# Kernel tuning notes

Hardware: AMD Instinct MI355X
Metric: run time of the kernel (lower is better)

## Reference

```python
"""One inference step of a 2-layer interleaved hybrid decoder (RG-LRU / S5), prompt and sample groups.

Trunk: layer i uses token mixer (i mod 2): 0 -> RG-LRU recurrent block (Griffin/Hawk), 1 -> grouped MIMO
complex-diagonal S5 layer. Every layer: x += post_norm(mixer(pre_norm(x))); x += post_norm(swiglu(pre_norm(x))).
16 learned meta tokens are prepended to each prompt sequence and dropped from y_prompt.

Inputs:
  x_prompt       (BATCH, SEQ, D_MODEL)
  x_sample       (DEC_BATCH, DEC_SEQ, D_MODEL)
  state_lru_h    (N_LRU_LAYERS, DEC_BATCH, D_RNN)              RG-LRU hidden state
  state_lru_conv (N_LRU_LAYERS, DEC_BATCH, CONV_W-1, D_RNN)     last 3 conv-input rows
  state_s5_re    (N_S5_LAYERS, DEC_BATCH, S5_GROUPS, S5_STATE)  Re of S5 state
  state_s5_im    (N_S5_LAYERS, DEC_BATCH, S5_GROUPS, S5_STATE)  Im of S5 state
  followed by the weights.
Output tuple:
  (y_prompt (BATCH, SEQ, D_MODEL), y_sample (DEC_BATCH, DEC_SEQ, D_MODEL),
   new_lru_h_prompt (N_LRU_LAYERS, BATCH, D_RNN), new_lru_conv_prompt (N_LRU_LAYERS, BATCH, CONV_W-1, D_RNN),
   new_s5_re_prompt (N_S5_LAYERS, BATCH, S5_GROUPS, S5_STATE), new_s5_im_prompt (same),
   new_lru_h_sample (N_LRU_LAYERS, DEC_BATCH, D_RNN), new_lru_conv_sample (N_LRU_LAYERS, DEC_BATCH, CONV_W-1, D_RNN),
   new_s5_re_sample (N_S5_LAYERS, DEC_BATCH, S5_GROUPS, S5_STATE), new_s5_im_sample (same))
"""
import math
import jax, jax.numpy as jnp
from jax import lax

D_MODEL = 1024
BATCH = 8
SEQ = 2048
DEPTH = 2
DEC_BATCH = 128
DEC_SEQ = 1

N_MIXERS = 2
N_META = 16
RMS_EPS = 1e-6
D_RNN = -(-4 * D_MODEL // (3 * 128)) * 128
LRU_BLOCKS = 16
LRU_BW = D_RNN // LRU_BLOCKS
CONV_W = 4
LRU_C = 8.0
S5_GROUP = 16
S5_GROUPS = D_MODEL // S5_GROUP
S5_STATE = 64
CHUNK = 128
D_FF = -(-8 * D_MODEL // (3 * 256)) * 256
N_LRU_LAYERS = (DEPTH + N_MIXERS - 1) // N_MIXERS
N_S5_LAYERS = DEPTH // N_MIXERS


def rms_norm(x, g):
    xf = x.astype(jnp.float32)
    y = xf * lax.rsqrt(jnp.mean(xf * xf, axis=-1, keepdims=True) + RMS_EPS)
    return (y * g.astype(jnp.float32)).astype(x.dtype)


def swiglu(x, w_in, w_out):
    gate, up = jnp.split(x @ w_in, 2, axis=-1)
    return (jax.nn.silu(gate) * up) @ w_out


def causal_conv(x, buf, w, b):
    T = x.shape[1]
    xp = jnp.concatenate([buf.astype(x.dtype), x], axis=1)
    y = b + sum(w[k] * xp[:, k:k + T] for k in range(CONV_W))
    return y, xp[:, T:]


def lru_scan(a, b, h0):
    def step(h, ab):
        a_t, b_t = ab
        h = a_t * h + b_t
        return h, h
    h_last, hs = lax.scan(step, h0, (a.swapaxes(0, 1), b.swapaxes(0, 1)))
    return h_last, hs.swapaxes(0, 1)


def rglru_mixer(xn, h0, conv0, w_in, w_conv, b_conv, w_a, b_a, w_x, b_x, lam, w_out):
    B, T, _ = xn.shape
    xb, gb = jnp.split(xn @ w_in, 2, axis=-1)
    xc, conv_new = causal_conv(xb, conv0, w_conv, b_conv)
    xblk = xc.reshape(B, T, LRU_BLOCKS, LRU_BW)
    r = jax.nn.sigmoid(jnp.einsum('bthi,hij->bthj', xblk, w_a).reshape(B, T, D_RNN) + b_a)
    ig = jax.nn.sigmoid(jnp.einsum('bthi,hij->bthj', xblk, w_x).reshape(B, T, D_RNN) + b_x)
    log_a = -LRU_C * r.astype(jnp.float32) * jax.nn.softplus(-lam.astype(jnp.float32))
    a = jnp.exp(log_a)
    b = jnp.sqrt(-jnp.expm1(2.0 * log_a)) * (ig * xc).astype(jnp.float32)
    h_last, hs = lru_scan(a, b, h0.astype(jnp.float32))
    out = (hs.astype(xn.dtype) * jax.nn.gelu(gb)) @ w_out
    return out, h_last, conv_new


def _combine(e1, e2):
    a1, b1 = e1
    a2, b2 = e2
    return a1 * a2, a2 * b1 + b2


def s5_block(h0, u, abar, bbar, c):
    bu = jnp.einsum('btgc,gpc->btgp', u.astype(jnp.complex64), bbar)
    a = jnp.broadcast_to(abar, bu.shape)
    a_cum, h_loc = lax.associative_scan(_combine, (a, bu), axis=1)
    h = h_loc + a_cum * h0[:, None]
    y = jnp.real(jnp.einsum('gcp,btgp->btgc', c, h))
    return h[:, -1], y


def s5_mixer(xn, h0_re, h0_im, lead, lam_re, lam_im, log_dt, b_re, b_im, c_re, c_im, d_skip, w_out):
    B, T, D = xn.shape
    f32 = jnp.float32
    A = lax.complex(lam_re.astype(f32), lam_im.astype(f32))
    dt = jnp.exp(log_dt.astype(f32))[:, None]
    abar = jnp.exp(dt * A)
    bbar = ((abar - 1.0) / A)[:, :, None] * lax.complex(b_re.astype(f32), b_im.astype(f32))
    c = lax.complex(c_re.astype(f32), c_im.astype(f32))
    u = xn.astype(f32).reshape(B, T, S5_GROUPS, S5_GROUP)
    h0 = lax.complex(h0_re.astype(f32), h0_im.astype(f32))
    h, y_lead = s5_block(h0, u[:, :lead], abar, bbar, c)
    ys = [y_lead]
    n_rest = (T - lead) // CHUNK
    if n_rest > 0:
        u_rest = u[:, lead:].reshape(B, n_rest, CHUNK, S5_GROUPS, S5_GROUP).swapaxes(0, 1)
        h, y_rest = lax.scan(lambda hc, uc: s5_block(hc, uc, abar, bbar, c), h, u_rest)
        ys.append(y_rest.swapaxes(0, 1).reshape(B, T - lead, S5_GROUPS, S5_GROUP))
    y = jnp.concatenate(ys, axis=1).reshape(B, T, D) + d_skip.astype(f32) * xn.astype(f32)
    z = jax.nn.gelu(y).astype(xn.dtype)
    za, zb = jnp.split(z @ w_out, 2, axis=-1)
    return za * jax.nn.sigmoid(zb), jnp.real(h), jnp.imag(h)


def setup_inputs(seed: int = 0) -> dict:
    key = jax.random.key(seed)
    ks = jax.random.split(key, 32)
    nrm = jax.random.normal
    f32 = jnp.float32
    L1, L2 = N_LRU_LAYERS, N_S5_LAYERS
    a0 = jax.random.uniform(ks[14], (L1, D_RNN), f32, 0.9, 0.999)
    n_idx = jnp.arange(S5_STATE, dtype=f32)
    return {
        'x_prompt': nrm(ks[0], (BATCH, SEQ, D_MODEL), f32),
        'x_sample': nrm(ks[1], (DEC_BATCH, DEC_SEQ, D_MODEL), f32),
        'state_lru_h': 0.5 * nrm(ks[2], (L1, DEC_BATCH, D_RNN), f32),
        'state_lru_conv': nrm(ks[3], (L1, DEC_BATCH, CONV_W - 1, D_RNN), f32),
        'state_s5_re': 0.5 * nrm(ks[4], (L2, DEC_BATCH, S5_GROUPS, S5_STATE), f32),
        'state_s5_im': 0.5 * nrm(ks[5], (L2, DEC_BATCH, S5_GROUPS, S5_STATE), f32),
        'meta_tokens': nrm(ks[6], (N_META, D_MODEL), f32),
        'norm_gains': 1.0 + 0.1 * nrm(ks[7], (DEPTH, 4, D_MODEL), f32),
        'lru_w_in': nrm(ks[8], (L1, D_MODEL, 2 * D_RNN), f32) * D_MODEL ** -0.5,
        'lru_w_conv': nrm(ks[9], (L1, CONV_W, D_RNN), f32) * CONV_W ** -0.5,
        'lru_b_conv': 0.01 * nrm(ks[10], (L1, D_RNN), f32),
        'lru_w_a': nrm(ks[11], (L1, LRU_BLOCKS, LRU_BW, LRU_BW), f32) * LRU_BW ** -0.5,
        'lru_b_a': 0.1 * nrm(ks[12], (L1, D_RNN), f32),
        'lru_w_x': nrm(ks[13], (L1, LRU_BLOCKS, LRU_BW, LRU_BW), f32) * LRU_BW ** -0.5,
        'lru_b_x': 0.1 * nrm(ks[15], (L1, D_RNN), f32),
        'lru_lambda': jnp.log(a0) - jnp.log1p(-a0),
        'lru_w_out': nrm(ks[16], (L1, D_RNN, D_MODEL), f32) * D_RNN ** -0.5,
        's5_lambda_re': -0.5 + 0.01 * nrm(ks[17], (L2, S5_GROUPS, S5_STATE), f32),
        's5_lambda_im': math.pi * n_idx + 0.01 * nrm(ks[18], (L2, S5_GROUPS, S5_STATE), f32),
        's5_log_dt': jax.random.uniform(ks[19], (L2, S5_GROUPS), f32, math.log(0.001), math.log(0.1)),
        's5_b_re': nrm(ks[20], (L2, S5_GROUPS, S5_STATE, S5_GROUP), f32) * (2 * S5_GROUP) ** -0.5,
        's5_b_im': nrm(ks[21], (L2, S5_GROUPS, S5_STATE, S5_GROUP), f32) * (2 * S5_GROUP) ** -0.5,
        's5_c_re': nrm(ks[22], (L2, S5_GROUPS, S5_GROUP, S5_STATE), f32) * S5_STATE ** -0.5,
        's5_c_im': nrm(ks[23], (L2, S5_GROUPS, S5_GROUP, S5_STATE), f32) * S5_STATE ** -0.5,
        's5_d': nrm(ks[24], (L2, D_MODEL), f32),
        's5_w_out': nrm(ks[25], (L2, D_MODEL, 2 * D_MODEL), f32) * D_MODEL ** -0.5,
        'ffn_w_in': nrm(ks[26], (DEPTH, D_MODEL, 2 * D_FF), f32) * D_MODEL ** -0.5,
        'ffn_w_out': nrm(ks[27], (DEPTH, D_FF, D_MODEL), f32) * D_FF ** -0.5,
    }


def reference(x_prompt, x_sample, state_lru_h, state_lru_conv, state_s5_re, state_s5_im,
              meta_tokens, norm_gains, lru_w_in, lru_w_conv, lru_b_conv, lru_w_a, lru_b_a,
              lru_w_x, lru_b_x, lru_lambda, lru_w_out, s5_lambda_re, s5_lambda_im, s5_log_dt,
              s5_b_re, s5_b_im, s5_c_re, s5_c_im, s5_d, s5_w_out, ffn_w_in, ffn_w_out):
    Bp = x_prompt.shape[0]
    x_p = jnp.concatenate(
        [jnp.broadcast_to(meta_tokens.astype(x_prompt.dtype)[None], (Bp, N_META, D_MODEL)), x_prompt], axis=1)
    x_s = x_sample
    lru_h_p, lru_cv_p, s5_re_p, s5_im_p = [], [], [], []
    lru_h_s, lru_cv_s, s5_re_s, s5_im_s = [], [], [], []
    for i in range(DEPTH):
        g = norm_gains[i]
        j = i // N_MIXERS
        xn_p = rms_norm(x_p, g[0])
        xn_s = rms_norm(x_s, g[0])
        if i % N_MIXERS == 0:
            prm = (lru_w_in[j], lru_w_conv[j], lru_b_conv[j], lru_w_a[j], lru_b_a[j],
                   lru_w_x[j], lru_b_x[j], lru_lambda[j], lru_w_out[j])
            m_p, h_p, cv_p = rglru_mixer(xn_p, jnp.zeros((Bp, D_RNN), jnp.float32),
                                         jnp.zeros((Bp, CONV_W - 1, D_RNN), x_p.dtype), *prm)
            m_s, h_s, cv_s = rglru_mixer(xn_s, state_lru_h[j], state_lru_conv[j], *prm)
            lru_h_p.append(h_p); lru_cv_p.append(cv_p)
            lru_h_s.append(h_s); lru_cv_s.append(cv_s)
        else:
            prm = (s5_lambda_re[j], s5_lambda_im[j], s5_log_dt[j], s5_b_re[j], s5_b_im[j],
                   s5_c_re[j], s5_c_im[j], s5_d[j], s5_w_out[j])
            zeros_state = jnp.zeros((Bp, S5_GROUPS, S5_STATE), jnp.float32)
            m_p, re_p, im_p = s5_mixer(xn_p, zeros_state, zeros_state, N_META, *prm)
            m_s, re_s, im_s = s5_mixer(xn_s, state_s5_re[j], state_s5_im[j], x_s.shape[1], *prm)
            s5_re_p.append(re_p); s5_im_p.append(im_p)
            s5_re_s.append(re_s); s5_im_s.append(im_s)
        x_p = x_p + rms_norm(m_p, g[1])
        x_s = x_s + rms_norm(m_s, g[1])
        x_p = x_p + rms_norm(swiglu(rms_norm(x_p, g[2]), ffn_w_in[i], ffn_w_out[i]), g[3])
        x_s = x_s + rms_norm(swiglu(rms_norm(x_s, g[2]), ffn_w_in[i], ffn_w_out[i]), g[3])
    y_prompt = x_p[:, N_META:]
    y_sample = x_s
    new_lru_h_prompt = jnp.stack(lru_h_p)
    new_lru_conv_prompt = jnp.stack(lru_cv_p)
    new_s5_re_prompt = jnp.stack(s5_re_p)
    new_s5_im_prompt = jnp.stack(s5_im_p)
    new_lru_h_sample = jnp.stack(lru_h_s)
    new_lru_conv_sample = jnp.stack(lru_cv_s)
    new_s5_re_sample = jnp.stack(s5_re_s)
    new_s5_im_sample = jnp.stack(s5_im_s)
    return (y_prompt, y_sample, new_lru_h_prompt, new_lru_conv_prompt, new_s5_re_prompt, new_s5_im_prompt,
            new_lru_h_sample, new_lru_conv_sample, new_s5_re_sample, new_s5_im_sample)
```

## Files before the change

kernel.hip:

```cpp
#include <hip/hip_runtime.h>
#include <cstdio>
#include <cstdint>
namespace pg8 {
#define PG8_LAS __attribute__((address_space(3)))
typedef unsigned short bf16_t;
typedef short bf16x8 __attribute__((ext_vector_type(8)));
typedef float f32x4 __attribute__((ext_vector_type(4)));
typedef unsigned u32x4 __attribute__((ext_vector_type(4)));
constexpr int BM = 256, BK = 64, HALF = 128, HTB = HALF * BK * 2  , STAGE_BYTES = 8 * HTB, NXCD = 8, WGM = 8;

__host__ __device__ __forceinline__ int lds_byte(int r, int c) { const int st = (r >> 4) * 2 + (c >> 5), rr = r & 15, cc = c & 31, ob = rr * 64 + cc * 2; return st * 1024 + (ob ^ (((ob >> 9) & 1) << 5)); }
__host__ __device__ __forceinline__ void stage_rc(int b, int& R, int& C) { const int st = b / 1024, sb = b % 1024, swz = sb ^ (((sb >> 9) & 1) << 5); R = (st >> 1) * 16 + swz / 64; C = (st & 1) * 32 + (swz % 64) / 2; }
__host__ __device__ __forceinline__ int perm32(int rho) { const int n = rho >> 4, i = rho & 15; return 8 * (i >> 2) + 4 * n + (i & 3); }

struct Unit { int pm, pn, koff, ks; };
struct Gemm { const bf16_t* A; const bf16_t* Bt; int M, N, K, ld; };

struct StaticOrder {
    int nM, nN, nwg, G, c;
    __host__ __device__ void init(int M, int N, int G_, int c_) { nM = M / BM; nN = N / BM; nwg = nM * nN; G = G_; c = c_; }
    __host__ __device__ bool next(int i, Unit& u) const {
        const long L = (long)i * G + c; if (L >= nwg) return false;
        int wgid = (int)L; { const int q = nwg / NXCD, r = nwg % NXCD, xcd = wgid % NXCD, off = wgid / NXCD; wgid = (xcd < r ? xcd * (q + 1) : r * (q + 1) + (xcd - r) * q) + off; }
        const int nig = WGM * nN, gid = wgid / nig, fm = gid * WGM, gsz = (nM - fm) < WGM ? (nM - fm) : WGM;
// ... 552 lines not shown
            GAS v2u* o8 = (GAS v2u*)(XN + (size_t)r * D) + lane;
#pragma unroll
            for (int j = 0; j < 4; ++j) o8[64 * j] = o[j];
        }
    }
}

constexpr int L2_XB = 0, L2_XCA = 23552, L2_XCF = 50176, L2_AGG = 101376, L2_CW = 107520;
typedef float f32x2 __attribute__((ext_vector_type(2)));

__device__ __forceinline__ void lru2_block(const Ctx& C) {
    const int b = C.vcu >> 5, h = (C.vcu >> 1) & 15, half = C.vcu & 1;
    const int tid = C.tid, lane = C.lane, w = C.wave, fr = lane & 15, fq = lane >> 4, ch0 = 88 * h;
    LAS bf16* XB = (LAS bf16*)(C.lds + RING_OFF + L2_XB); LAS bf16* XCA = (LAS bf16*)(C.lds + RING_OFF + L2_XCA); LAS float* XCF = (LAS float*)(C.lds + RING_OFF + L2_XCF);
    LAS f32x2* AGG = (LAS f32x2*)(C.lds + RING_OFF + L2_AGG); LAS float* CW = (LAS float*)(C.lds + RING_OFF + L2_CW);
    const bf16* XG = (const bf16*)(C.ws + WS_R1); bf16* A2 = (bf16*)(C.ws + WS_R2);
    float ba[3], bx[3], c1[3]; int chg[3], cll[3]; bool valid[3]; bf16x8 bA[3][3], bX[3][3];
    { const bf16* WG = (const bf16*)(C.ws + WS_WGT);
#pragma unroll
      for (int nt = 0; nt < 3; ++nt) { const int cl = 48 * half + 16 * nt + fr; valid[nt] = cl < 88; cll[nt] = cl < 88 ? cl : 87; chg[nt] = ch0 + cll[nt];
          ba[nt] = C.in[I_LBA][chg[nt]]; bx[nt] = C.in[I_LBX][chg[nt]]; c1[nt] = -8.0f * 1.442695041f * log1pf(expf(-C.in[I_LLAM][chg[nt]]));
#pragma unroll
          for (int ks = 0; ks < 3; ++ks) { bA[nt][ks] = *(const GAS bf16x8*)(WG + ((size_t)(h * 2 + 0) * 96 + cl) * 96 + ks * 32 + fq * 8);
              bX[nt][ks] = *(const GAS bf16x8*)(WG + ((size_t)(h * 2 + 1) * 96 + cl) * 96 + ks * 32 + fq * 8); } } }
    __syncthreads();
    for (int e = tid; e < 5 * 96; e += 512) { const int k = e / 96, i = e % 96; float v = 0.f;
        if (i < 88) v = (k < 4) ? C.in[I_LWCONV][k * DR + ch0 + i] : C.in[I_LBCONV][ch0 + i];
        CW[e] = v; }
    for (int e = tid; e < 128 * 16; e += 512) XCA[(e >> 4) * 104 + 88 + (e & 15)] = 0;
#define LRU_ROW(t) (((t) < NMETA) ? (size_t)(R_META + (t)) : (size_t)b * SEQ + (size_t)((t) - NMETA))
#define LRU_LOAD(c, pf) do { _Pragma("unroll") for (int q = 0; q < 3; ++q) { const int e = tid + 512 * q; (pf)[q] = (v4u){0u, 0u, 0u, 0u}; \
        if (e < 131 * 11) { const int rr = e / 11, pc = e % 11, t = 128 * (c) - 3 + rr; if (t >= 0 && t < NMETA + SEQ) (pf)[q] = *(const GAS v4u*)(XG + LRU_ROW(t) * 2816 + ch0 + pc * 8); } } } while (0)
#define LRU_PUT(pf) do { _Pragma("unroll") for (int q = 0; q < 3; ++q) { const int e = tid + 512 * q; if (e < 131 * 11) { const int rr = e / 11, pc = e % 11; *(LAS v4u*)(XB + rr * 88 + pc * 8) = (pf)[q]; } } } while (0)
    { v4u pf[3]; LRU_LOAD(0, pf); LRU_PUT(pf); }
    __syncthreads();
    float hc[3] = {0.f, 0.f, 0.f};
    for (int c = 0; c < 17; ++c) {
        const int nvw = (c < 16) ? 8 : 1;
        v4u pf[3];
        if (c < 16) LRU_LOAD(c + 1, pf);
#pragma unroll
        for (int q = 0; q < 3; ++q) { const int e = tid + 512 * q;
            if (e < 11 * 128) { const int pc = e >> 7, tl = e & 127; float acc[8];
                { const f32x4 b0 = *(const LAS f32x4*)(CW + 4 * 96 + pc * 8), b1 = *(const LAS f32x4*)(CW + 4 * 96 + pc * 8 + 4);
                  acc[0] = b0.x; acc[1] = b0.y; acc[2] = b0.z; acc[3] = b0.w; acc[4] = b1.x; acc[5] = b1.y; acc[6] = b1.z; acc[7] = b1.w; }
#pragma unroll
                for (int k = 0; k < 4; ++k) { const v4u xv = *(const LAS v4u*)(XB + (tl + k) * 88 + pc * 8);
                    const f32x4 w0 = *(const LAS f32x4*)(CW + k * 96 + pc * 8), w1 = *(const LAS f32x4*)(CW + k * 96 + pc * 8 + 4);
                    acc[0] += w0.x * bflo(xv.x); acc[1] += w0.y * bfhi(xv.x); acc[2] += w0.z * bflo(xv.y); acc[3] += w0.w * bfhi(xv.y);
                    acc[4] += w1.x * bflo(xv.z); acc[5] += w1.y * bfhi(xv.z); acc[6] += w1.z * bflo(xv.w); acc[7] += w1.w * bfhi(xv.w); }
                v4u o; o.x = pk2(acc[0], acc[1]); o.y = pk2(acc[2], acc[3]); o.z = pk2(acc[4], acc[5]); o.w = pk2(acc[6], acc[7]);
                *(LAS v4u*)(XCA + tl * 104 + pc * 8) = o;
                *(LAS f32x4*)(XCF + tl * 100 + pc * 8) = (f32x4){acc[0], acc[1], acc[2], acc[3]}; *(LAS f32x4*)(XCF + tl * 100 + pc * 8 + 4) = (f32x4){acc[4], acc[5], acc[6], acc[7]}; } }
        __syncthreads();
        float A_[3][4], B_[3][4], cA[3], cB[3], gg[3][4];
        {
            bf16x8 a[3];
#pragma unroll
            for (int ks = 0; ks < 3; ++ks) a[ks] = *(const LAS bf16x8*)(XCA + (16 * w + fr) * 104 + ks * 32 + fq * 8);
#pragma unroll
            for (int nt = 0; nt < 3; ++nt) {
                if (w < nvw) {
#pragma unroll
                    for (int j = 0; j < 4; ++j) { const int t = 128 * c + 16 * w + 4 * fq + j; gg[nt][j] = bf2f(XG[LRU_ROW(t) * 2816 + DR + chg[nt]]); } }
                f32x4 accR = {0.f, 0.f, 0.f, 0.f}, accI = {0.f, 0.f, 0.f, 0.f};
#pragma unroll
                for (int ks = 0; ks < 3; ++ks) { accR = __builtin_amdgcn_mfma_f32_16x16x32_bf16(a[ks], bA[nt][ks], accR, 0, 0, 0);
                    accI = __builtin_amdgcn_mfma_f32_16x16x32_bf16(a[ks], bX[nt][ks], accI, 0, 0, 0); }
                float av[4], bv[4];
#pragma unroll
                for (int j = 0; j < 4; ++j) { const float xc = XCF[(16 * w + 4 * fq + j) * 100 + cll[nt]];
                    const float r = sigmoid_f(accR[j] + ba[nt]), ig = sigmoid_f(accI[j] + bx[nt]);
                    const float aa = __builtin_amdgcn_exp2f(c1[nt] * r);
                    const float om = __builtin_fmaf(-aa, aa, 1.0f);
                    av[j] = aa; bv[j] = __builtin_amdgcn_sqrtf(om > 0.f ? om : 0.f) * (ig * xc); }
                A_[nt][0] = av[0]; B_[nt][0] = bv[0];
#pragma unroll
                for (int j = 1; j < 4; ++j) { A_[nt][j] = av[j] * A_[nt][j - 1]; B_[nt][j] = av[j] * B_[nt][j - 1] + bv[j]; }
                const float tA = A_[nt][3], tB = B_[nt][3];
                const float gA0 = __shfl(tA, fr), gB0 = __shfl(tB, fr), gA1 = __shfl(tA, fr + 16), gB1 = __shfl(tB, fr + 16);
                const float gA2 = __shfl(tA, fr + 32), gB2 = __shfl(tB, fr + 32), gA3 = __shfl(tA, fr + 48), gB3 = __shfl(tB, fr + 48);
                const float c2A = gA1 * gA0, c2B = gA1 * gB0 + gB1, c3A = gA2 * c2A, c3B = gA2 * c2B + gB2;
                float tilA = gA3 * c3A, tilB = gA3 * c3B + gB3;
                cA[nt] = fq == 0 ? 1.f : (fq == 1 ? gA0 : (fq == 2 ? c2A : c3A)); cB[nt] = fq == 0 ? 0.f : (fq == 1 ? gB0 : (fq == 2 ? c2B : c3B));
                if (w >= nvw) { tilA = 1.f; tilB = 0.f; }
                if (fq == 0) AGG[((c & 1) * 8 + w) * 48 + nt * 16 + fr] = (f32x2){tilA, tilB};
            }
        }
        __syncthreads();
#pragma unroll
        for (int nt = 0; nt < 3; ++nt) { float hcur = hc[nt], hst = hc[nt];
#pragma unroll
            for (int ww = 0; ww < 8; ++ww) { const f32x2 ag = AGG[((c & 1) * 8 + ww) * 48 + nt * 16 + fr]; if (ww == w) hst = hcur; hcur = ag.y + ag.x * hcur; }
            hc[nt] = hcur;
            if (w < nvw) { const float hb = cB[nt] + cA[nt] * hst;
#pragma unroll
                for (int j = 0; j < 4; ++j) { const float hj = B_[nt][j] + A_[nt][j] * hb; const int t = 128 * c + 16 * w + 4 * fq + j;
                    if (valid[nt] && (b == 0 || t >= NMETA)) A2[LRU_ROW(t) * DR + chg[nt]] = (bf16)f2bf(hj * gg[nt][j]); } } }
        if (c < 16) LRU_PUT(pf);
        __syncthreads();
    }
    if (w == 0 && fq == 0) {
#pragma unroll
        for (int nt = 0; nt < 3; ++nt) if (valid[nt]) C.out[O_LHP + (size_t)b * DR + chg[nt]] = hc[nt]; }
    if (tid < 3 * 48) { const int k = tid / 48, cl = 48 * half + tid % 48;
        if (cl < 88) C.out[O_LCP + ((size_t)b * 3 + k) * DR + ch0 + cl] = bf2f(XG[((size_t)b * SEQ + (SEQ - 3 + k)) * 2816 + ch0 + cl]); }
    if (b == 0) {
        const float* cs = C.in[I_LC]; const float* h0 = C.in[I_LH];
#pragma unroll
        for (int q = 0; q < 3; ++q) { const int e = tid + 512 * q;
            if (e < 11 * 128) { const int pc = e >> 7, i = e & 127, c8 = ch0 + pc * 8; float acc[8], xs[4][8];
                { const v4u xv = *(const GAS v4u*)(XG + (size_t)(R_SMP + i) * 2816 + c8);
                  xs[3][0] = bflo(xv.x); xs[3][1] = bfhi(xv.x); xs[3][2] = bflo(xv.y); xs[3][3] = bfhi(xv.y); xs[3][4] = bflo(xv.z); xs[3][5] = bfhi(xv.z); xs[3][6] = bflo(xv.w); xs[3][7] = bfhi(xv.w); }
#pragma unroll
                for (int k = 0; k < 3; ++k) { const f32x4 s0 = *(const GAS f32x4*)(cs + ((size_t)i * 3 + k) * DR + c8), s1 = *(const GAS f32x4*)(cs + ((size_t)i * 3 + k) * DR + c8 + 4);
                    xs[k][0] = s0.x; xs[k][1] = s0.y; xs[k][2] = s0.z; xs[k][3] = s0.w; xs[k][4] = s1.x; xs[k][5] = s1.y; xs[k][6] = s1.z; xs[k][7] = s1.w; }
#pragma unroll
                for (int u = 0; u < 8; ++u) { acc[u] = CW[4 * 96 + pc * 8 + u];
#pragma unroll
                    for (int k = 0; k < 4; ++k) acc[u] += CW[k * 96 + pc * 8 + u] * xs[k][u]; }
                v4u o; o.x = pk2(acc[0], acc[1]); o.y = pk2(acc[2], acc[3]); o.z = pk2(acc[4], acc[5]); o.w = pk2(acc[6], acc[7]);
                *(LAS v4u*)(XCA + i * 104 + pc * 8) = o;
                *(LAS f32x4*)(XCF + i * 100 + pc * 8) = (f32x4){acc[0], acc[1], acc[2], acc[3]}; *(LAS f32x4*)(XCF + i * 100 + pc * 8 + 4) = (f32x4){acc[4], acc[5], acc[6], acc[7]};
                if (half == 0) {
#pragma unroll
                    for (int k = 0; k < 3; ++k) { float* op = C.out + O_LCS + ((size_t)i * 3 + k) * DR + c8;
                        *(GAS f32x4*)op = (f32x4){xs[k + 1][0], xs[k + 1][1], xs[k + 1][2], xs[k + 1][3]}; *(GAS f32x4*)(op + 4) = (f32x4){xs[k + 1][4], xs[k + 1][5], xs[k + 1][6], xs[k + 1][7]}; } } } }
        __syncthreads();
        bf16x8 a[3];
#pragma unroll
        for (int ks = 0; ks < 3; ++ks) a[ks] = *(const LAS bf16x8*)(XCA + (16 * w + fr) * 104 + ks * 32 + fq * 8);
#pragma unroll
        for (int nt = 0; nt < 3; ++nt) {
            f32x4 accR = {0.f, 0.f, 0.f, 0.f}, accI = {0.f, 0.f, 0.f, 0.f};
#pragma unroll
            for (int ks = 0; ks < 3; ++ks) { accR = __builtin_amdgcn_mfma_f32_16x16x32_bf16(a[ks], bA[nt][ks], accR, 0, 0, 0);
                accI = __builtin_amdgcn_mfma_f32_16x16x32_bf16(a[ks], bX[nt][ks], accI, 0, 0, 0); }
#pragma unroll
            for (int j = 0; j < 4; ++j) { const int i = 16 * w + 4 * fq + j; const float xc = XCF[i * 100 + cll[nt]];
                const float r = sigmoid_f(accR[j] + ba[nt]), ig = sigmoid_f(accI[j] + bx[nt]);
                const float aa = __builtin_amdgcn_exp2f(c1[nt] * r);
                const float om = __builtin_fmaf(-aa, aa, 1.0f);
                const float bb = __builtin_amdgcn_sqrtf(om > 0.f ? om : 0.f) * (ig * xc);
                const float hn = aa * h0[(size_t)i * DR + chg[nt]] + bb;
                const float g1 = bf2f(XG[(size_t)(R_SMP + i) * 2816 + DR + chg[nt]]);
                if (valid[nt]) { A2[(size_t)(R_SMP + i) * DR + chg[nt]] = (bf16)f2bf(hn * g1); C.out[O_LHS + (size_t)i * DR + chg[nt]] = hn; } }
        }
    }
#undef LRU_ROW
#undef LRU_LOAD
#undef LRU_PUT
}

constexpr int S5_EB = 0, S5_HB = 76032;
__device__ __forceinline__ void s5_item(const Ctx& C, int it) {
    const int tid = C.tid, lane = C.lane, wave = C.wave, fr = lane & 15, fq = lane >> 4;
    const bool smp = it >= 512; const int g = smp ? it - 512 : (it & 63), b = smp ? 0 : (it >> 6);
    const int rb0 = smp ? 1032 : b * 129, nrow = smp ? 128 : 129, nm = smp ? 8 : 9;
    LAS float* EB = (LAS float*)(C.lds + RING_OFF + S5_EB); LAS bf16* HB = (LAS bf16*)(C.lds + RING_OFF + S5_HB);
    const bf16* U = (const bf16*)(C.ws + WS_R1) + ((size_t)rb0 * 64 + g) * 256;
    const bf16* WE = (const bf16*)(C.ws + WS_S5WE) + (size_t)g * 128 * 256; const bf16* WY = (const bf16*)(C.ws + WS_S5WY) + (size_t)g * 256 * 384;
    const float* S5C = (const float*)(C.ws + WS_S5C); bf16* Z = (bf16*)(C.ws + WS_R2);
    __syncthreads();
    { bf16x8 bE[8];
#pragma unroll
      for (int ks = 0; ks < 8; ++ks) bE[ks] = *(const GAS bf16x8*)(WE + (size_t)(16 * wave + fr) * 256 + ks * 32 + fq * 8);
      for (int m = 0; m < nm; ++m) { f32x4 acc = {0.f, 0.f, 0.f, 0.f}; const bf16* ar = U + (size_t)(16 * m + fr) * 16384 + fq * 8;
#pragma unroll
          for (int ks = 0; ks < 8; ++ks) { const bf16x8 a = *(const GAS bf16x8*)(ar + ks * 32); acc = __builtin_amdgcn_mfma_f32_16x16x32_bf16(a, bE[ks], acc, 0, 0, 0); }
#pragma unroll
          for (int j = 0; j < 4; ++j) EB[(16 * m + 4 * fq + j) * 132 + 16 * wave + fr] = acc[j]; } }
    __syncthreads();
    if (!smp) {
        if (wave == 0) { const int p = lane; const float ar = S5C[0 * 4096 + g * 64 + p], ai = S5C[1 * 4096 + g * 64 + p]; float hr = 0.f, hi = 0.f;
            for (int k0 = 0; k0 < 129; k0 += 8) { float er[8], ei[8];
#pragma unroll
                for (int q = 0; q < 8; ++q) { const int k = (k0 + q) < 129 ? (k0 + q) : 128; er[q] = EB[k * 132 + p]; ei[q] = EB[k * 132 + 64 + p]; }
#pragma unroll
                for (int q = 0; q < 8; ++q) { const int k = k0 + q; if (k < 129) { HB[k * 136 + p] = (bf16)f2bf(hr); HB[k * 136 + 64 + p] = (bf16)f2bf(hi);
                        const float nr = ar * hr - ai * hi + er[q], ni = ar * hi + ai * hr + ei[q]; hr = nr; hi = ni; } } }
            C.out[O_SRP + ((size_t)b * 64 + g) * 64 + p] = hr; C.out[O_SIP + ((size_t)b * 64 + g) * 64 + p] = hi; }
    } else {
        for (int e = tid; e < 128 * 64; e += 512) { const int i = e >> 6, p = e & 63;
            const float h0r = C.in[I_SRE][((size_t)i * 64 + g) * 64 + p], h0i = C.in[I_SIM][((size_t)i * 64 + g) * 64 + p];
            HB[i * 136 + p] = (bf16)f2bf(h0r); HB[i * 136 + 64 + p] = (bf16)f2bf(h0i);
            const float er = EB[i * 132 + p], ei = EB[i * 132 + 64 + p];
            const float a1r = S5C[2 * 4096 + g * 64 + p], a1i = S5C[3 * 4096 + g * 64 + p], mr = S5C[4 * 4096 + g * 64 + p], mi = S5C[5 * 4096 + g * 64 + p];
            C.out[O_SRS + ((size_t)i * 64 + g) * 64 + p] = a1r * h0r - a1i * h0i + (mr * er - mi * ei);
            C.out[O_SIS + ((size_t)i * 64 + g) * 64 + p] = a1r * h0i + a1i * h0r + (mr * ei + mi * er); }
    }
    __syncthreads();
    { bf16x8 bY[2][12];
#pragma unroll
      for (int nt = 0; nt < 2; ++nt)
#pragma unroll
          for (int ks = 0; ks < 12; ++ks) bY[nt][ks] = *(const GAS bf16x8*)(WY + (size_t)(16 * (2 * wave + nt) + fr) * 384 + ks * 32 + fq * 8);
      const float dsk = C.in[I_SD][16 * g + fr];
      for (int m = 0; m < nm; ++m) { f32x4 acc[2] = {{0.f, 0.f, 0.f, 0.f}, {0.f, 0.f, 0.f, 0.f}}; const bf16* ar = U + (size_t)(16 * m + fr) * 16384 + fq * 8;
#pragma unroll
          for (int ks = 0; ks < 12; ++ks) { bf16x8 a;
              if (ks < 8) a = *(const GAS bf16x8*)(ar + ks * 32); else a = *(const LAS bf16x8*)(HB + (16 * m + fr) * 136 + (ks - 8) * 32 + fq * 8);
              acc[0] = __builtin_amdgcn_mfma_f32_16x16x32_bf16(a, bY[0][ks], acc[0], 0, 0, 0);
              acc[1] = __builtin_amdgcn_mfma_f32_16x16x32_bf16(a, bY[1][ks], acc[1], 0, 0, 0); }
#pragma unroll
          for (int nt = 0; nt < 2; ++nt) { const int t = 2 * wave + nt;
#pragma unroll
              for (int j = 0; j < 4; ++j) { const int rl = 16 * m + 4 * fq + j;
                  if (rl < nrow) { const float xnv = bf2f(U[(size_t)rl * 16384 + t * 16 + fr]);
                      const float z = gelu_tanh_f(acc[nt][j] + dsk * xnv);
                      long row = -1;
                      if (smp) { if (t == 0) row = R_SMP + rl; }
                      else if (rl == 0) { if (b == 0) row = R_META + t; }
                      else row = (long)b * SEQ + 16 * (rl - 1) + t;
                      if (row >= 0) Z[(size_t)row * D + 16 * g + fr] = (bf16)f2bf(z); } } } } }
}

constexpr int N_PHASES = 14;
#ifndef DUP_MASK
#define DUP_MASK 0
#endif
#define NREP(k) (((DUP_MASK >> (k)) & 1) ? 2 : 1)
__global__ void __launch_bounds__(NWAVES * 64, 2) hybrid_fwd(Args args) {
    extern __shared__ __attribute__((aligned(16))) unsigned char lds_raw[];
    Ctx C;
    C.lds = (LAS unsigned char*)lds_raw;
    C.tid = threadIdx.x; C.lane = C.tid & 63; C.wave = __builtin_amdgcn_readfirstlane(C.tid >> 6);
    C.G = gridDim.x; { const int bx = blockIdx.x; C.vcu = (C.G % 8 == 0) ? (bx % 8) * (C.G / 8) + bx / 8 : bx; }
    C.in = args.in; C.out = args.out; C.ws = args.ws;
    volatile LAS unsigned* MISC = (volatile LAS unsigned*)(C.lds + MISC_OFF);
    for (int u = C.tid; u < (LDS_BYTES - LDSCTL_OFF) / 4; u += NWAVES * 64) ((LAS unsigned*)(C.lds + LDSCTL_OFF))[u] = 0u;
    __syncthreads();
    const int lo = args.ph_lo, hi = args.ph_hi;
    XcdBarrier bar; bar.bar = (unsigned*)(C.ws + WS_CTL) + CW_BAR; bar.x = 0; bar.st = nullptr;
    if (hi - lo > 1) bar = xcd_barrier_post((unsigned*)(C.ws + WS_CTL) + CW_BAR, MISC + 8);
#define IN(k) (lo <= (k) && (k) < hi)
#define SEAM(k) do { if (IN(k) && IN((k) + 1)) xcd_barrier(bar); } while (0)
    const float* gain = args.in[I_GAIN];
    bf16* XN = (bf16*)(C.ws + WS_XN); bf16* R1 = (bf16*)(C.ws + WS_R1); bf16* R2 = (bf16*)(C.ws + WS_R2);

    if (IN(0)) { p0_prologue(C); } SEAM(0);
    if (IN(1)) {
        pg8::Gemm g{XN, (const bf16*)(C.ws + WS_W1T), MROWS, 2816, 1024, 1024}; pg8::StaticOrder S; S.init(MROWS, 2816, C.G, (int)blockIdx.x);
        pg8::EpiXG E{R1};
        pg8::gemm_phase<pg8::EpiXG, pg8::StaticOrder, PG8_ALIGN, PG8_SP2>(C.lds + RING_OFF, g, S, E);
    } SEAM(1);
    if (IN(2)) {
        lru2_block(C);
    } SEAM(2);
    if (IN(3)) {
        pg8::Gemm g{R2, (const bf16*)(C.ws + WS_W2T), 16384, 1024, 1408, 1408}; pg8::StaticOrder S; S.init(16384, 1024, C.G, (int)blockIdx.x);
        pg8::EpiPlain E{R1, 1024};
        pg8::gemm_phase<pg8::EpiPlain, pg8::StaticOrder, PG8_ALIGN, PG8_SP2>(C.lds + RING_OFF, g, S, E);
        pg8::Gemm g2{R2, (const bf16*)(C.ws + WS_W2T), MROWS, 1024, 128, 1408}; pg8::SplitOrder S2{4, 11, 128, C.G, (int)blockIdx.x, 64};
        pg8::EpiSlab E2{(float*)(C.ws + WS_SLAB), 1024};
        pg8::gemm_phase<pg8::EpiSlab, pg8::SplitOrder, PG8_ALIGN, PG8_SP2>(C.lds + RING_OFF, g2, S2, E2);
    } SEAM(3);
    if (IN(4)) { nr_phase<0>(C, R1, gain + 1 * D, gain + 2 * D, 11, 1024, false); } SEAM(4);
    if (IN(5)) {
        pg8::Gemm g{XN, (const bf16*)(C.ws + WS_W3T), MROWS, 5632, 1024, 1024}; pg8::StaticOrder S; S.init(MROWS, 5632, C.G, (int)blockIdx.x);
        pg8::EpiGated<0> E{R1, 2816};
        pg8::gemm_phase<pg8::EpiGated<0>, pg8::StaticOrder, PG8_ALIGN, PG8_SP2>(C.lds + RING_OFF, g, S, E);
    } SEAM(5);
    if (IN(6)) {
        pg8::Gemm g{R1, (const bf16*)(C.ws + WS_W4T), 16384, 1024, 2816, 2816}; pg8::StaticOrder S; S.init(16384, 1024, C.G, (int)blockIdx.x);
        pg8::EpiPlain E{R2, 1024};
        pg8::gemm_phase<pg8::EpiPlain, pg8::StaticOrder, PG8_ALIGN, PG8_SP2>(C.lds + RING_OFF, g, S, E);
        pg8::Gemm g2{R1, (const bf16*)(C.ws + WS_W4T), MROWS, 1024, 256, 2816}; pg8::SplitOrder S2{4, 11, 256, C.G, (int)blockIdx.x, 64};
        pg8::EpiSlab E2{(float*)(C.ws + WS_SLAB), 1024};
        pg8::gemm_phase<pg8::EpiSlab, pg8::SplitOrder, PG8_ALIGN, PG8_SP2>(C.lds + RING_OFF, g2, S2, E2);
    } SEAM(6);
    if (IN(7)) { nr_phase<1>(C, R2, gain + 3 * D, gain + 4 * D, 11, 1024, false); } SEAM(7);
    if (IN(8)) {
        for (int it = C.vcu; it < 576; it += C.G) s5_item(C, it);
    } SEAM(8);
    if (IN(9)) {
        pg8::Gemm g{R2, (const bf16*)(C.ws + WS_W5T), 16384, 2048, 1024, 1024}; pg8::StaticOrder S; S.init(16384, 2048, C.G, (int)blockIdx.x);
        pg8::EpiGated<1> E{R1, 1024};
        pg8::gemm_phase<pg8::EpiGated<1>, pg8::StaticOrder, PG8_ALIGN, PG8_SP2>(C.lds + RING_OFF, g, S, E);
        pg8::Gemm g2{R2, (const bf16*)(C.ws + WS_W5T), MROWS, 2048, 256, 1024}; pg8::SplitOrder S2{8, 4, 256, C.G, (int)blockIdx.x, 64};
        pg8::EpiSlab E2{(float*)(C.ws + WS_SLAB), 2048};
        pg8::gemm_phase<pg8::EpiSlab, pg8::SplitOrder, PG8_ALIGN, PG8_SP2>(C.lds + RING_OFF, g2, S2, E2);
    } SEAM(9);
    if (IN(10)) { nr_phase<2>(C, R1, gain + 5 * D, gain + 6 * D, 4, 2048, true); } SEAM(10);
    if (IN(11)) {
        pg8::Gemm g{XN, (const bf16*)(C.ws + WS_W3T) + (size_t)5632 * 1024, MROWS, 5632, 1024, 1024}; pg8::StaticOrder S; S.init(MROWS, 5632, C.G, (int)blockIdx.x);
        pg8::EpiGated<0> E{R1, 2816};
        pg8::gemm_phase<pg8::EpiGated<0>, pg8::StaticOrder, PG8_ALIGN, PG8_SP2>(C.lds + RING_OFF, g, S, E);
    } SEAM(11);
    if (IN(12)) {
        pg8::Gemm g{R1, (const bf16*)(C.ws + WS_W4T) + (size_t)1024 * 2816, 16384, 1024, 2816, 2816}; pg8::StaticOrder S; S.init(16384, 1024, C.G, (int)blockIdx.x);
        pg8::EpiPlain E{R2, 1024};
        pg8::gemm_phase<pg8::EpiPlain, pg8::StaticOrder, PG8_ALIGN, PG8_SP2>(C.lds + RING_OFF, g, S, E);
        pg8::Gemm g2{R1, (const bf16*)(C.ws + WS_W4T) + (size_t)1024 * 2816, MROWS, 1024, 256, 2816}; pg8::SplitOrder S2{4, 11, 256, C.G, (int)blockIdx.x, 64};
        pg8::EpiSlab E2{(float*)(C.ws + WS_SLAB), 1024};
        pg8::gemm_phase<pg8::EpiSlab, pg8::SplitOrder, PG8_ALIGN, PG8_SP2>(C.lds + RING_OFF, g2, S2, E2);
    } SEAM(12);
    if (IN(13)) { nr_phase<3>(C, R2, gain + 7 * D, gain, 11, 1024, false); }
#undef IN
#undef SEAM
}

#ifndef MK_ONE_LAUNCH
#define MK_ONE_LAUNCH 1
#endif
extern "C" void kernel_launch(void* const* d_in, const int* in_sizes, int n_in, void* d_out, int out_size, void* d_ws, size_t ws_size, hipStream_t stream) {
    static int grid = 0;
    if (grid == 0) {
        if (n_in != 28 || out_size != (int)O_END || ws_size < WS_END) { fprintf(stderr, "kernel_launch: unexpected shapes: n_in %d out %d ws %zu (need %zu)\n", n_in, out_size, ws_size, (size_t)WS_END); grid = -1; return; }
        int dev = 0, cus = 0, per_cu = 0;
        if (hipGetDevice(&dev) != hipSuccess || hipDeviceGetAttribute(&cus, hipDeviceAttributeMultiprocessorCount, dev) != hipSuccess) { grid = -1; return; }
        if (hipFuncSetAttribute((const void*)hybrid_fwd, hipFuncAttributeMaxDynamicSharedMemorySize, LDS_BYTES) != hipSuccess) { fprintf(stderr, "kernel_launch: hipFuncSetAttribute failed\n"); grid = -1; return; }
        if (hipOccupancyMaxActiveBlocksPerMultiprocessor(&per_cu, (const void*)hybrid_fwd, NWAVES * 64, LDS_BYTES) != hipSuccess || per_cu < 1) { fprintf(stderr, "kernel_launch: occupancy query says %d\n", per_cu); }
        (void)hipGetLastError();
        grid = cus;
        if (grid != 256) fprintf(stderr, "kernel_launch: %d CUs (built for 256)\n", grid);
    }
    if (grid < 0) return;
    (void)in_sizes;
    if (hipMemsetAsync((char*)d_ws + WS_CTL, 0, CTL_ZERO_BYTES, stream) != hipSuccess) return;
    Args a{};
    for (int i = 0; i < 28; ++i) a.in[i] = (const float*)d_in[i];
    a.out = (float*)d_out; a.ws = (unsigned char*)d_ws;
#if MK_ONE_LAUNCH
    a.ph_lo = 0; a.ph_hi = N_PHASES;
    hipLaunchKernelGGL(hybrid_fwd, dim3(grid), dim3(NWAVES * 64), LDS_BYTES, stream, a);
#else
    for (int p = 0; p < N_PHASES; ++p) for (int rep = 0; rep < NREP(p); ++rep) { a.ph_lo = p; a.ph_hi = p + 1;
        hipLaunchKernelGGL(hybrid_fwd, dim3(grid), dim3(NWAVES * 64), LDS_BYTES, stream, a); }
#endif
}
```

Baseline: 1.314 ms.

## Parallelize S5 chunk scan across lanes and stage U tile in LDS

The S5 item now stages the U input tile into LDS once and reuses it for both the input projection and the output GEMM, instead of reading it from global memory twice. The prompt scan no longer runs as a single-wave serial loop over 129 steps. It becomes a blocked parallel scan: each lane combines 4 rows locally, partial states are passed between lane quarters with shuffles and powers of A, and this is fused directly with the MFMA projection outputs, so the EB buffer is gone. The output GEMM swaps operands so each lane writes 4 packed bf16 values per store, and the sample path computes only the one column tile it needs. In exchange the scan uses more arithmetic, produces results with a different floating-point association order, and leaves waves 4 and up idle during the scan phase.

```diff
diff --git a/kernel.hip b/kernel.hip
--- a/kernel.hip
+++ b/kernel.hip
@@ -728,67 +728,114 @@
 #undef LRU_PUT
 }
 
-constexpr int S5_EB = 0, S5_HB = 76032;
+constexpr int S5_UL = 0, S5_HB = 76032;
+#define CMUL_R(ar, ai, br, bi) ((ar) * (br) - (ai) * (bi))
+#define CMUL_I(ar, ai, br, bi) ((ar) * (bi) + (ai) * (br))
 __device__ __forceinline__ void s5_item(const Ctx& C, int it) {
-    const int tid = C.tid, lane = C.lane, wave = C.wave, fr = lane & 15, fq = lane >> 4;
+    const int tid = C.tid, lane = C.lane, w = C.wave, fr = lane & 15, fq = lane >> 4;
     const bool smp = it >= 512; const int g = smp ? it - 512 : (it & 63), b = smp ? 0 : (it >> 6);
     const int rb0 = smp ? 1032 : b * 129, nrow = smp ? 128 : 129, nm = smp ? 8 : 9;
-    LAS float* EB = (LAS float*)(C.lds + RING_OFF + S5_EB); LAS bf16* HB = (LAS bf16*)(C.lds + RING_OFF + S5_HB);
+    LAS bf16* UL = (LAS bf16*)(C.lds + RING_OFF + S5_UL); LAS bf16* HB = (LAS bf16*)(C.lds + RING_OFF + S5_HB);
     const bf16* U = (const bf16*)(C.ws + WS_R1) + ((size_t)rb0 * 64 + g) * 256;
     const bf16* WE = (const bf16*)(C.ws + WS_S5WE) + (size_t)g * 128 * 256; const bf16* WY = (const bf16*)(C.ws + WS_S5WY) + (size_t)g * 256 * 384;
     const float* S5C = (const float*)(C.ws + WS_S5C); bf16* Z = (bf16*)(C.ws + WS_R2);
     __syncthreads();
-    { bf16x8 bE[8];
-#pragma unroll
-      for (int ks = 0; ks < 8; ++ks) bE[ks] = *(const GAS bf16x8*)(WE + (size_t)(16 * wave + fr) * 256 + ks * 32 + fq * 8);
-      for (int m = 0; m < nm; ++m) { f32x4 acc = {0.f, 0.f, 0.f, 0.f}; const bf16* ar = U + (size_t)(16 * m + fr) * 16384 + fq * 8;
-#pragma unroll
-          for (int ks = 0; ks < 8; ++ks) { const bf16x8 a = *(const GAS bf16x8*)(ar + ks * 32); acc = __builtin_amdgcn_mfma_f32_16x16x32_bf16(a, bE[ks], acc, 0, 0, 0); }
-#pragma unroll
-          for (int j = 0; j < 4; ++j) EB[(16 * m + 4 * fq + j) * 132 + 16 * wave + fr] = acc[j]; } }
-    __syncthreads();
+    for (int e = tid; e < nrow * 32; e += 512) { const int row = e >> 5, pc = e & 31; *(LAS v4u*)(UL + row * 264 + pc * 8) = *(const GAS v4u*)(U + (size_t)row * 16384 + pc * 8); }
+    __syncthreads();
+    if (w < 4) {
+        const int p = 16 * w + fr;
+        bf16x8 bRe[8], bIm[8];
+#pragma unroll
+        for (int ks = 0; ks < 8; ++ks) { bRe[ks] = *(const GAS bf16x8*)(WE + (size_t)p * 256 + ks * 32 + fq * 8); bIm[ks] = *(const GAS bf16x8*)(WE + (size_t)(64 + p) * 256 + ks * 32 + fq * 8); }
+        if (!smp) {
+            const float q1r = S5C[0 * 4096 + g * 64 + p], q1i = S5C[1 * 4096 + g * 64 + p];
+            const float q2r = CMUL_R(q1r, q1i, q1r, q1i), q2i = CMUL_I(q1r, q1i, q1r, q1i);
+            const float q4r = CMUL_R(q2r, q2i, q2r, q2i), q4i = CMUL_I(q2r, q2i, q2r, q2i);
+            const float q8r = CMUL_R(q4r, q4i, q4r, q4i), q8i = CMUL_I(q4r, q4i, q4r, q4i);
+            const float q16r = CMUL_R(q8r, q8i, q8r, q8i), q16i = CMUL_I(q8r, q8i, q8r, q8i);
+            const float q12r = CMUL_R(q4r, q4i, q8r, q8i), q12i = CMUL_I(q4r, q4i, q8r, q8i);
+            const float qfr = fq == 0 ? 1.f : (fq == 1 ? q4r : (fq == 2 ? q8r : q12r)), qfi = fq == 0 ? 0.f : (fq == 1 ? q4i : (fq == 2 ? q8i : q12i));
+            float Hsr = 0.f, Hsi = 0.f;
+            for (int m = 0; m < 9; ++m) {
+                f32x4 aR = {0.f, 0.f, 0.f, 0.f}, aI = {0.f, 0.f, 0.f, 0.f};
+#pragma unroll
+                for (int ks = 0; ks < 8; ++ks) { const bf16x8 a = *(const LAS bf16x8*)(UL + (16 * m + fr) * 264 + ks * 32 + fq * 8);
+                    aR = __builtin_amdgcn_mfma_f32_16x16x32_bf16(a, bRe[ks], aR, 0, 0, 0); aI = __builtin_amdgcn_mfma_f32_16x16x32_bf16(a, bIm[ks], aI, 0, 0, 0); }
+                float Lr = aR[0], Li = aI[0];
+#pragma unroll
+                for (int j = 1; j < 4; ++j) { const float nr = CMUL_R(q1r, q1i, Lr, Li) + aR[j], ni = CMUL_I(q1r, q1i, Lr, Li) + aI[j]; Lr = nr; Li = ni; }
+                const float T0r = __shfl(Lr, fr), T0i = __shfl(Li, fr), T1r = __shfl(Lr, fr + 16), T1i = __shfl(Li, fr + 16);
+                const float T2r = __shfl(Lr, fr + 32), T2i = __shfl(Li, fr + 32), T3r = __shfl(Lr, fr + 48), T3i = __shfl(Li, fr + 48);
+                const float c2r = CMUL_R(q4r, q4i, T0r, T0i) + T1r, c2i = CMUL_I(q4r, q4i, T0r, T0i) + T1i;
+                const float c3r = CMUL_R(q4r, q4i, c2r, c2i) + T2r, c3i = CMUL_I(q4r, q4i, c2r, c2i) + T2i;
+                const float ttr = CMUL_R(q4r, q4i, c3r, c3i) + T3r, tti = CMUL_I(q4r, q4i, c3r, c3i) + T3i;
+                const float cfr = fq == 0 ? 0.f : (fq == 1 ? T0r : (fq == 2 ? c2r : c3r)), cfi = fq == 0 ? 0.f : (fq == 1 ? T0i : (fq == 2 ? c2i : c3i));
+                float sr = CMUL_R(qfr, qfi, Hsr, Hsi) + cfr, si = CMUL_I(qfr, qfi, Hsr, Hsi) + cfi;
+#pragma unroll
+                for (int j = 0; j < 4; ++j) { const int k = 16 * m + 4 * fq + j;
+                    HB[k * 136 + p] = (bf16)f2bf(sr); HB[k * 136 + 64 + p] = (bf16)f2bf(si);
+                    const float nr = CMUL_R(q1r, q1i, sr, si) + aR[j], ni = CMUL_I(q1r, q1i, sr, si) + aI[j]; sr = nr; si = ni;
+                    if (m == 8 && j == 0 && fq == 0) { C.out[O_SRP + ((size_t)b * 64 + g) * 64 + p] = sr; C.out[O_SIP + ((size_t)b * 64 + g) * 64 + p] = si; } }
+                const float nHr = CMUL_R(q16r, q16i, Hsr, Hsi) + ttr, nHi = CMUL_I(q16r, q16i, Hsr, Hsi) + tti; Hsr = nHr; Hsi = nHi;
+            }
+        } else {
+            const float a1r = S5C[2 * 4096 + g * 64 + p], a1i = S5C[3 * 4096 + g * 64 + p], mr = S5C[4 * 4096 + g * 64 + p], mi = S5C[5 * 4096 + g * 64 + p];
+            for (int m = 0; m < 8; ++m) {
+                f32x4 aR = {0.f, 0.f, 0.f, 0.f}, aI = {0.f, 0.f, 0.f, 0.f};
+#pragma unroll
+                for (int ks = 0; ks < 8; ++ks) { const bf16x8 a = *(const LAS bf16x8*)(UL + (16 * m + fr) * 264 + ks * 32 + fq * 8);
+                    aR = __builtin_amdgcn_mfma_f32_16x16x32_bf16(a, bRe[ks], aR, 0, 0, 0); aI = __builtin_amdgcn_mfma_f32_16x16x32_bf16(a, bIm[ks], aI, 0, 0, 0); }
+#pragma unroll
+                for (int j = 0; j < 4; ++j) { const int i = 16 * m + 4 * fq + j;
+                    const float h0r = C.in[I_SRE][((size_t)i * 64 + g) * 64 + p], h0i = C.in[I_SIM][((size_t)i * 64 + g) * 64 + p];
+                    HB[i * 136 + p] = (bf16)f2bf(h0r); HB[i * 136 + 64 + p] = (bf16)f2bf(h0i);
+                    C.out[O_SRS + ((size_t)i * 64 + g) * 64 + p] = CMUL_R(a1r, a1i, h0r, h0i) + CMUL_R(mr, mi, aR[j], aI[j]);
+                    C.out[O_SIS + ((size_t)i * 64 + g) * 64 + p] = CMUL_I(a1r, a1i, h0r, h0i) + CMUL_I(mr, mi, aR[j], aI[j]); }
+            }
+        }
+    }
+    __syncthreads();
+    const f32x4 dsk = *(const GAS f32x4*)(C.in[I_SD] + 16 * g + 4 * fq);
     if (!smp) {
-        if (wave == 0) { const int p = lane; const float ar = S5C[0 * 4096 + g * 64 + p], ai = S5C[1 * 4096 + g * 64 + p]; float hr = 0.f, hi = 0.f;
-            for (int k0 = 0; k0 < 129; k0 += 8) { float er[8], ei[8];
-#pragma unroll
-                for (int q = 0; q < 8; ++q) { const int k = (k0 + q) < 129 ? (k0 + q) : 128; er[q] = EB[k * 132 + p]; ei[q] = EB[k * 132 + 64 + p]; }
-#pragma unroll
-                for (int q = 0; q < 8; ++q) { const int k = k0 + q; if (k < 129) { HB[k * 136 + p] = (bf16)f2bf(hr); HB[k * 136 + 64 + p] = (bf16)f2bf(hi);
-                        const float nr = ar * hr - ai * hi + er[q], ni = ar * hi + ai * hr + ei[q]; hr = nr; hi = ni; } } }
-            C.out[O_SRP + ((size_t)b * 64 + g) * 64 + p] = hr; C.out[O_SIP + ((size_t)b * 64 + g) * 64 + p] = hi; }
+        bf16x8 bY[2][12];
+#pragma unroll
+        for (int nt = 0; nt < 2; ++nt)
+#pragma unroll
+            for (int ks = 0; ks < 12; ++ks) bY[nt][ks] = *(const GAS bf16x8*)(WY + (size_t)(16 * (2 * w + nt) + fr) * 384 + ks * 32 + fq * 8);
+        for (int m = 0; m < 9; ++m) {
+            f32x4 acc[2] = {{0.f, 0.f, 0.f, 0.f}, {0.f, 0.f, 0.f, 0.f}};
+#pragma unroll
+            for (int ks = 0; ks < 12; ++ks) { bf16x8 a;
+                if (ks < 8) a = *(const LAS bf16x8*)(UL + (16 * m + fr) * 264 + ks * 32 + fq * 8); else a = *(const LAS bf16x8*)(HB + (16 * m + fr) * 136 + (ks - 8) * 32 + fq * 8);
+                acc[0] = __builtin_amdgcn_mfma_f32_16x16x32_bf16(bY[0][ks], a, acc[0], 0, 0, 0);
+                acc[1] = __builtin_amdgcn_mfma_f32_16x16x32_bf16(bY[1][ks], a, acc[1], 0, 0, 0); }
+            const int rl = 16 * m + fr;
+            if (rl < 129 && (rl > 0 || b == 0)) {
+#pragma unroll
+                for (int nt = 0; nt < 2; ++nt) { const int t = 2 * w + nt;
+                    const v2u xw = *(const LAS v2u*)(UL + rl * 264 + t * 16 + 4 * fq);
+                    const float z0 = gelu_tanh_f(acc[nt][0] + dsk.x * bflo(xw.x)), z1 = gelu_tanh_f(acc[nt][1] + dsk.y * bfhi(xw.x));
+                    const float z2 = gelu_tanh_f(acc[nt][2] + dsk.z * bflo(xw.y)), z3 = gelu_tanh_f(acc[nt][3] + dsk.w * bfhi(xw.y));
+                    const size_t row = (rl == 0) ? (size_t)(R_META + t) : (size_t)b * SEQ + 16 * (rl - 1) + t;
+                    v2u o; o.x = pk2(z0, z1); o.y = pk2(z2, z3);
+                    *(GAS v2u*)(Z + row * D + 16 * g + 4 * fq) = o; } }
+        }
     } else {
-        for (int e = tid; e < 128 * 64; e += 512) { const int i = e >> 6, p = e & 63;
-            const float h0r = C.in[I_SRE][((size_t)i * 64 + g) * 64 + p], h0i = C.in[I_SIM][((size_t)i * 64 + g) * 64 + p];
-            HB[i * 136 + p] = (bf16)f2bf(h0r); HB[i * 136 + 64 + p] = (bf16)f2bf(h0i);
-            const float er = EB[i * 132 + p], ei = EB[i * 132 + 64 + p];
-            const float a1r = S5C[2 * 4096 + g * 64 + p], a1i = S5C[3 * 4096 + g * 64 + p], mr = S5C[4 * 4096 + g * 64 + p], mi = S5C[5 * 4096 + g * 64 + p];
-            C.out[O_SRS + ((size_t)i * 64 + g) * 64 + p] = a1r * h0r - a1i * h0i + (mr * er - mi * ei);
-            C.out[O_SIS + ((size_t)i * 64 + g) * 64 + p] = a1r * h0i + a1i * h0r + (mr * ei + mi * er); }
-    }
-    __syncthreads();
-    { bf16x8 bY[2][12];
-#pragma unroll
-      for (int nt = 0; nt < 2; ++nt)
-#pragma unroll
-          for (int ks = 0; ks < 12; ++ks) bY[nt][ks] = *(const GAS bf16x8*)(WY + (size_t)(16 * (2 * wave + nt) + fr) * 384 + ks * 32 + fq * 8);
-      const float dsk = C.in[I_SD][16 * g + fr];
-      for (int m = 0; m < nm; ++m) { f32x4 acc[2] = {{0.f, 0.f, 0.f, 0.f}, {0.f, 0.f, 0.f, 0.f}}; const bf16* ar = U + (size_t)(16 * m + fr) * 16384 + fq * 8;
-#pragma unroll
-          for (int ks = 0; ks < 12; ++ks) { bf16x8 a;
-              if (ks < 8) a = *(const GAS bf16x8*)(ar + ks * 32); else a = *(const LAS bf16x8*)(HB + (16 * m + fr) * 136 + (ks - 8) * 32 + fq * 8);
-              acc[0] = __builtin_amdgcn_mfma_f32_16x16x32_bf16(a, bY[0][ks], acc[0], 0, 0, 0);
-              acc[1] = __builtin_amdgcn_mfma_f32_16x16x32_bf16(a, bY[1][ks], acc[1], 0, 0, 0); }
-#pragma unroll
-          for (int nt = 0; nt < 2; ++nt) { const int t = 2 * wave + nt;
-#pragma unroll
-              for (int j = 0; j < 4; ++j) { const int rl = 16 * m + 4 * fq + j;
-                  if (rl < nrow) { const float xnv = bf2f(U[(size_t)rl * 16384 + t * 16 + fr]);
-                      const float z = gelu_tanh_f(acc[nt][j] + dsk * xnv);
-                      long row = -1;
-                      if (smp) { if (t == 0) row = R_SMP + rl; }
-                      else if (rl == 0) { if (b == 0) row = R_META + t; }
-                      else row = (long)b * SEQ + 16 * (rl - 1) + t;
-                      if (row >= 0) Z[(size_t)row * D + 16 * g + fr] = (bf16)f2bf(z); } } } } }
+        bf16x8 bY0[12];
+#pragma unroll
+        for (int ks = 0; ks < 12; ++ks) bY0[ks] = *(const GAS bf16x8*)(WY + (size_t)fr * 384 + ks * 32 + fq * 8);
+        f32x4 acc = {0.f, 0.f, 0.f, 0.f};
+#pragma unroll
+        for (int ks = 0; ks < 12; ++ks) { bf16x8 a;
+            if (ks < 8) a = *(const LAS bf16x8*)(UL + (16 * w + fr) * 264 + ks * 32 + fq * 8); else a = *(const LAS bf16x8*)(HB + (16 * w + fr) * 136 + (ks - 8) * 32 + fq * 8);
+            acc = __builtin_amdgcn_mfma_f32_16x16x32_bf16(bY0[ks], a, acc, 0, 0, 0); }
+        const int i = 16 * w + fr;
+        const v2u xw = *(const LAS v2u*)(UL + i * 264 + 4 * fq);
+        const float z0 = gelu_tanh_f(acc[0] + dsk.x * bflo(xw.x)), z1 = gelu_tanh_f(acc[1] + dsk.y * bfhi(xw.x));
+        const float z2 = gelu_tanh_f(acc[2] + dsk.z * bflo(xw.y)), z3 = gelu_tanh_f(acc[3] + dsk.w * bfhi(xw.y));
+        v2u o; o.x = pk2(z0, z1); o.y = pk2(z2, z3);
+        *(GAS v2u*)(Z + (size_t)(R_SMP + i) * D + 16 * g + 4 * fq) = o;
+    }
 }
 
 constexpr int N_PHASES = 14;
```

Result: faster. 1.209 ms (-8.0%).
